# Kernel optimization log

Hardware: AMD Instinct MI355X
Metric: run time of the kernel (lower is better)

Reference implementation:

```python
import math
import jax, jax.numpy as jnp
from jax import lax
import numpy as np

D_MODEL = 1024
BATCH = 8
SEQ = 4096
DEPTH = 4

GRID_W = 64
CTX_LEN = 256
EPS = 1e-6

MLA_HEADS = 4
MLA_Q_LORA = 256
MLA_KV_LORA = 128
MLA_NOPE = 128
MLA_ROPE = 64
MLA_V = 128
MLA_WIDTH = MLA_HEADS * MLA_V
MLA_SCALE = (MLA_NOPE + MLA_ROPE) ** -0.5
ROPE_BASE = 10000.0
Q_BLOCK = 128

CM_GROUPS = 4
CM_WIDTH = 256
CM_GROUP_DIM = CM_WIDTH // CM_GROUPS
CM_CHUNK = 128

SSD_WIDTH = 256
SSD_HEAD_DIM = 64
SSD_HEADS = SSD_WIDTH // SSD_HEAD_DIM
SSD_GROUPS = 2
SSD_STATE = 128
SSD_CONV = 3
SSD_CHUNK = 128
SSD_CONV_DIM = SSD_WIDTH + 2 * SSD_GROUPS * SSD_STATE

MIX_WIDTH = MLA_WIDTH + CM_WIDTH + SSD_WIDTH
D_FF = 4 * D_MODEL

IN_PARTS = [MLA_Q_LORA, MLA_KV_LORA, MLA_ROPE, 2 * CM_WIDTH, SSD_WIDTH, SSD_CONV_DIM, 2 * SSD_HEADS]
IN_WIDTH = sum(IN_PARTS)
IN_SPLIT_IDX = [int(i) for i in np.cumsum(IN_PARTS)[:-1]]


def rmsnorm(x, g):
    xf = x.astype(jnp.float32)
    y = xf * lax.rsqrt(jnp.mean(xf * xf, axis=-1, keepdims=True) + EPS)
    return (y * g.astype(jnp.float32)).astype(x.dtype)


def layernorm(x, g):
    xf = x.astype(jnp.float32)
    mu = jnp.mean(xf, axis=-1, keepdims=True)
    var = jnp.mean(jnp.square(xf - mu), axis=-1, keepdims=True)
    return ((xf - mu) * lax.rsqrt(var + EPS) * g.astype(jnp.float32)).astype(x.dtype)


def modulate(h, shift, scale):
    return h * (1 + scale) + shift


def split_projection(p):
    return jnp.split(p, IN_SPLIT_IDX, axis=-1)


def axial_rope_angles(n_tokens):
    rows_n = n_tokens // GRID_W
    row = jnp.repeat(jnp.arange(rows_n, dtype=jnp.float32), GRID_W)
    col = jnp.tile(jnp.arange(GRID_W, dtype=jnp.float32), rows_n)
    axis_dim = MLA_ROPE // 2
    inv_freq = ROPE_BASE ** (-jnp.arange(0, axis_dim, 2, dtype=jnp.float32) / axis_dim)
    return row[:, None] * inv_freq, col[:, None] * inv_freq


def rotate_half(x, ang):
    x1, x2 = jnp.split(x, 2, axis=-1)
    cos = jnp.cos(ang)[None, :, None, :].astype(x.dtype)
    sin = jnp.sin(ang)[None, :, None, :].astype(x.dtype)
    return jnp.concatenate([x1 * cos - x2 * sin, x1 * sin + x2 * cos], axis=-1)


def apply_axial_rope(x, ang_row, ang_col):
    xr, xc = jnp.split(x, 2, axis=-1)
    return jnp.concatenate([rotate_half(xr, ang_row), rotate_half(xc, ang_col)], axis=-1)


def mla_q(x_q, g_q, w_uq):
    b, l, _ = x_q.shape
    q = (rmsnorm(x_q, g_q) @ w_uq).reshape(b, l, MLA_HEADS, MLA_NOPE + MLA_ROPE)
    return q[..., :MLA_NOPE], q[..., MLA_NOPE:]


def mla_kv(x_kv, x_kr, g_kv, w_ukv):
    b, l, _ = x_kv.shape
    kv = (rmsnorm(x_kv, g_kv) @ w_ukv).reshape(b, l, MLA_HEADS, MLA_NOPE + MLA_V)
    return kv[..., :MLA_NOPE], x_kr[:, :, None, :], kv[..., MLA_NOPE:]


def join_heads(nope, rope):
    rope = jnp.broadcast_to(rope, nope.shape[:-1] + (MLA_ROPE,))
    return jnp.concatenate([nope, rope], axis=-1)


def softmax_attend(q, k, v):
    s = jnp.einsum('bqhd,bkhd->bhqk', q, k).astype(jnp.float32) * MLA_SCALE
    p = jax.nn.softmax(s, axis=-1).astype(v.dtype)
    return jnp.einsum('bhqk,bkhd->bqhd', p, v)


def blocked_attention(q, k, v):
    b, l, h, d = q.shape
    nb = l // Q_BLOCK
    qb = q.reshape(b, nb, Q_BLOCK, h, d).transpose(1, 0, 2, 3, 4)
    o = lax.map(lambda blk: softmax_attend(blk, k, v), qb)
    return o.transpose(1, 0, 2, 3, 4).reshape(b, l, h * v.shape[-1])


def chunk_token_mlp(x_cm, g_norm, w_s, b_s):
    b, l, _ = x_cm.shape
    u, v = jnp.split(jax.nn.gelu(x_cm), 2, axis=-1)
    v = layernorm(v, g_norm).reshape(b, l // CM_CHUNK, CM_CHUNK, CM_GROUPS, CM_GROUP_DIM)
    v = jnp.einsum('gts,bcsgd->bctgd', w_s, v) + b_s.T[:, :, None]
    return u * v.reshape(b, l, CM_WIDTH)


def depthwise_conv(x, w, bias):
    ch = x.shape[-1]
    y = lax.conv_general_dilated(x, w[:, None, :], window_strides=(1,),
                                 padding=[(SSD_CONV // 2, SSD_CONV // 2)],
                                 dimension_numbers=('NWC', 'WIO', 'NWC'),
                                 feature_group_count=ch)
    return y + bias


def segsum(a):
    t = a.shape[-1]
    x = jnp.broadcast_to(a[..., None], a.shape + (t,))
    x = jnp.where(jnp.tril(jnp.ones((t, t), dtype=bool), -1), x, 0.0)
    xs = jnp.cumsum(x, axis=-2)
    return jnp.where(jnp.tril(jnp.ones((t, t), dtype=bool), 0), xs, -jnp.inf)


def ssd_chunked_scan(x, a, bm, cm, init_state, want_y):
    b, l, h, p = x.shape
    nc = l // SSD_CHUNK
    x = x.reshape(b, nc, SSD_CHUNK, h, p)
    bm = bm.reshape(b, nc, SSD_CHUNK, h, -1)
    cm = cm.reshape(b, nc, SSD_CHUNK, h, -1)
    a = a.reshape(b, nc, SSD_CHUNK, h).transpose(0, 3, 1, 2)
    a_cum = jnp.cumsum(a, axis=-1)
    decay_to_end = jnp.exp(a_cum[..., -1:] - a_cum).transpose(0, 2, 3, 1)[..., None]
    chunk_states = jnp.einsum('bclhn,bclhp->bchpn', bm * decay_to_end, x)
    states = jnp.concatenate([init_state[:, None], chunk_states], axis=1)
    chunk_decay = jnp.exp(segsum(jnp.pad(a_cum[..., -1], ((0, 0), (0, 0), (1, 0)))))
    states = jnp.einsum('bhzc,bchpn->bzhpn', chunk_decay, states)
    final_state = states[:, -1]
    if not want_y:
        return None, final_state
    scores = jnp.einsum('bclhn,bcshn->bhcls', cm, bm) * jnp.exp(segsum(a))
    y_diag = jnp.einsum('bhcls,bcshp->bclhp', scores, x)
    decay_from_start = jnp.exp(a_cum).transpose(0, 2, 3, 1)[..., None]
    y_off = jnp.einsum('bclhn,bchpn->bclhp', cm * decay_from_start, states[:, :-1])
    return (y_diag + y_off).reshape(b, l, h, p), final_state


def flip_seq(t, rev):
    return jnp.flip(t, axis=1) if rev else t


def ssd_mixer(z, xbc, dt_raw, conv_w, conv_b, dt_bias, a_log, d_skip, g_norm, init_states, want_y):
    b, l, _ = xbc.shape
    f32 = jnp.float32
    xbc = jax.nn.silu(depthwise_conv(xbc, conv_w, conv_b)).astype(f32)
    xs, bm, cm = jnp.split(xbc, [SSD_WIDTH, SSD_WIDTH + SSD_GROUPS * SSD_STATE], axis=-1)
    xs = xs.reshape(b, l, SSD_HEADS, SSD_HEAD_DIM)
    rep = SSD_HEADS // SSD_GROUPS
    bm = jnp.repeat(bm.reshape(b, l, SSD_GROUPS, SSD_STATE), rep, axis=2)
    cm = jnp.repeat(cm.reshape(b, l, SSD_GROUPS, SSD_STATE), rep, axis=2)
    dt = jax.nn.softplus(dt_raw.astype(f32).reshape(b, l, 2, SSD_HEADS) + dt_bias.astype(f32))
    a = -jnp.exp(a_log.astype(f32))
    d = d_skip.astype(f32)
    ys, finals = [], []
    for direction in range(2):
        rev = direction == 1
        dt_d = flip_seq(dt[:, :, direction], rev)
        x_d = flip_seq(xs, rev)
        y_d, fin = ssd_chunked_scan(x_d * dt_d[..., None], dt_d * a[direction],
                                    flip_seq(bm, rev), flip_seq(cm, rev),
                                    init_states[direction].astype(f32), want_y)
        finals.append(fin)
        if want_y:
            ys.append(flip_seq(y_d, rev) + d[direction][:, None] * xs)
    final_states = jnp.stack(finals)
    if not want_y:
        return None, final_states
    y = (ys[0] + ys[1]).reshape(b, l, SSD_WIDTH).astype(z.dtype)
    return rmsnorm(y * jax.nn.silu(z), g_norm), final_states


def sq_relu_mlp(h, w1, w2):
    return jnp.square(jax.nn.relu(h @ w1)) @ w2


def setup_inputs(seed: int = 0) -> dict:
    key = jax.random.key(seed)
    ks = jax.random.split(key, 32)
    f32 = jnp.float32

    def nrm(k, shape, scale):
        return jax.random.normal(k, shape, f32) * scale

    def gain(k, shape):
        return 1.0 + 0.05 * jax.random.normal(k, shape, f32)

    dt0 = jnp.exp(jax.random.uniform(ks[20], (DEPTH, 2, SSD_HEADS), f32, math.log(1e-3), math.log(1e-1)))
    return {
        'x': nrm(ks[0], (BATCH, SEQ, D_MODEL), 1.0),
        'c': nrm(ks[1], (BATCH, D_MODEL), 1.0),
        'ctx': nrm(ks[2], (BATCH, CTX_LEN, D_MODEL), 1.0),
        'c_ctx': nrm(ks[3], (D_MODEL,), 1.0),
        'w_ada': nrm(ks[4], (DEPTH, D_MODEL, 6 * D_MODEL), 0.5 * D_MODEL ** -0.5),
        'b_ada': nrm(ks[5], (DEPTH, 6 * D_MODEL), 0.02),
        'g_pre_mix': gain(ks[6], (DEPTH, D_MODEL)),
        'g_post_mix': gain(ks[7], (DEPTH, D_MODEL)),
        'g_pre_ff': gain(ks[8], (DEPTH, D_MODEL)),
        'g_post_ff': gain(ks[9], (DEPTH, D_MODEL)),
        'w_in': nrm(ks[10], (DEPTH, D_MODEL, IN_WIDTH), D_MODEL ** -0.5),
        'g_q': gain(ks[11], (DEPTH, MLA_Q_LORA)),
        'w_uq': nrm(ks[12], (DEPTH, MLA_Q_LORA, MLA_HEADS * (MLA_NOPE + MLA_ROPE)), MLA_Q_LORA ** -0.5),
        'g_kv': gain(ks[13], (DEPTH, MLA_KV_LORA)),
        'w_ukv': nrm(ks[14], (DEPTH, MLA_KV_LORA, MLA_HEADS * (MLA_NOPE + MLA_V)), MLA_KV_LORA ** -0.5),
        'cm_norm_g': gain(ks[15], (DEPTH, CM_WIDTH)),
        'cm_w_s': nrm(ks[16], (DEPTH, CM_GROUPS, CM_CHUNK, CM_CHUNK), CM_CHUNK ** -0.5),
        'cm_b_s': 1.0 + nrm(ks[17], (DEPTH, CM_GROUPS, CM_CHUNK), 0.02),
        'ssd_conv_w': nrm(ks[18], (DEPTH, SSD_CONV, SSD_CONV_DIM), SSD_CONV ** -0.5),
        'ssd_conv_b': nrm(ks[19], (DEPTH, SSD_CONV_DIM), 0.02),
        'ssd_dt_bias': dt0 + jnp.log(-jnp.expm1(-dt0)),
        'ssd_a_log': jnp.log(jax.random.uniform(ks[21], (DEPTH, 2, SSD_HEADS), f32, 1.0, 16.0)),
        'ssd_d': gain(ks[22], (DEPTH, 2, SSD_HEADS)),
        'ssd_norm_g': gain(ks[23], (DEPTH, SSD_WIDTH)),
        'w_out': nrm(ks[24], (DEPTH, MIX_WIDTH, D_MODEL), MIX_WIDTH ** -0.5),
        'w_ff1': nrm(ks[25], (DEPTH, D_MODEL, D_FF), D_MODEL ** -0.5),
        'w_ff2': nrm(ks[26], (DEPTH, D_FF, D_MODEL), D_FF ** -0.5),
    }


def reference(x, c, ctx, c_ctx, w_ada, b_ada, g_pre_mix, g_post_mix, g_pre_ff, g_post_ff,
              w_in, g_q, w_uq, g_kv, w_ukv, cm_norm_g, cm_w_s, cm_b_s,
              ssd_conv_w, ssd_conv_b, ssd_dt_bias, ssd_a_log, ssd_d, ssd_norm_g,
              w_out, w_ff1, w_ff2):
    b, n_lat, _ = x.shape
    n_ctx = ctx.shape[1]
    ang_row, ang_col = axial_rope_angles(n_lat)
# ... rest of the reference not shown
```

## Files before the change

kernel.hip:

```cpp
#include <hip/hip_runtime.h>
#include <hip/hip_cooperative_groups.h>
#include <cstdio>
namespace cg = cooperative_groups;

#define DI __device__ __forceinline__
typedef unsigned short u16;
using bf16x8 = __attribute__((ext_vector_type(8))) short;
using s16x4 = __attribute__((ext_vector_type(4))) short;
using f32x16 = __attribute__((ext_vector_type(16))) float;
using u32x4 = __attribute__((ext_vector_type(4))) unsigned;
using u32x2 = __attribute__((ext_vector_type(2))) unsigned;
using f32x4 = __attribute__((ext_vector_type(4))) float;
typedef __bf16 bf2_t __attribute__((ext_vector_type(2)));
typedef float f2_t __attribute__((ext_vector_type(2)));
#define MFMA(a, b, c) __builtin_amdgcn_mfma_f32_32x32x16_bf16((a), (b), (c), 0, 0, 0)

constexpr int NB = 8, SEQ = 4096, CTX = 256, SP = 4352, T = NB * SP, D = 1024, DFF = 4096;
constexpr int NIN = 1992, NINP = 2048, NCH = 34, DEPTH = 4;
constexpr int NTHR = 512;
constexpr int VT = 256;
constexpr int VSMEM = 75 * 1024;
constexpr int SMEM_BYTES = 2 * VSMEM;
constexpr float EPS = 1e-6f;
constexpr int CNT_STRIDE = 160;
// ... 580 lines not shown
DI void ssd_dt_arrays(const Params& p, int layer, int row0, int hh, int t, float* arr) {
  float* dt0 = arr;
  float* dt1 = arr + 128;
  float* c0 = arr + 256;
  float* s1 = arr + 384;
  float* a0 = arr + 512;
  float* a1 = arr + 640;
  const float d0 = softplus_f(p.dtraw[(size_t)(row0 + t) * 8 + hh] + p.dt_bias[layer * 8 + hh]);
  const float d1 = softplus_f(p.dtraw[(size_t)(row0 + t) * 8 + 4 + hh] + p.dt_bias[layer * 8 + 4 + hh]);
  dt0[t] = d0;
  dt1[t] = d1;
  a0[t] = -d0 * __expf(p.a_log[layer * 8 + hh]);
  a1[t] = -d1 * __expf(p.a_log[layer * 8 + 4 + hh]);
}
DI float wave_incl_prefix(float x, int lane) {
#pragma unroll
  for (int o = 1; o < 64; o <<= 1) {
    float y = __shfl_up(x, o);
    if (lane >= o) x += y;
  }
  return x;
}
DI void ssd_cum_arrays(int t, float* arr) {
  float* c0 = arr + 256;
  float* s1 = arr + 384;
  const float* a0 = arr + 512;
  const float* a1 = arr + 640;
  const int lane = t & 63, w = t >> 6;
  const float x0 = a0[t], o0 = a0[t ^ 64], x1 = a1[t], o1 = a1[t ^ 64];
  const float tot_o0 = wave_sum(o0), tot_o1 = wave_sum(o1), tot_x1 = wave_sum(x1);
  float p0 = wave_incl_prefix(x0, lane);
  float p1 = wave_incl_prefix(x1, lane);
  if (w == 1) p0 += tot_o0;
  float sf = tot_x1 - p1 + x1;
  if (w == 0) sf += tot_o1;
  c0[t] = p0;
  s1[t] = sf;
}

DI void ssd_s1_tasks(const Params& p, int layer, char* smem, int tb, int te, int stp) {
  const int ftid = ltid(), vb = ftid >> 8, tid = ftid & 255;
  u16* xsT0 = (u16*)(smem + vb * VSMEM);
  u16* xsT1 = xsT0 + 64 * 136;
  u16* BT = xsT1 + 64 * 136;
  float* arr = (float*)(BT + 128 * 136);
  float* w0 = arr + 768;
  float* w1 = w0 + 128;
  const int lane = tid & 63, wid = tid >> 6, r = lane & 31, h = lane >> 5;
  for (int t0 = tb; t0 < te; t0 += stp) {
    const int task = t0 + vb;
    const int hh = task & 3, bc = task >> 2, c = bc % NCH, b = bc / NCH;
    const int g = hh >> 1;
    const int row0 = bc * 128;
    const bool cPrev = (c != 0 && c != 32), cNext = (c != 31 && c != 33);
    __syncthreads();
    if (tid < 128) ssd_dt_arrays(p, layer, row0, hh, tid, arr);
    __syncthreads();
    if (tid < 128) ssd_cum_arrays(tid, arr);
    __syncthreads();
    if (tid < 128) {
      const float* dt0 = arr;
      const float* dt1 = arr + 128;
      const float* c0 = arr + 256;
      const float* s1 = arr + 384;
      w0[tid] = __expf(c0[127] - c0[tid]) * dt0[tid];
      w1[tid] = __expf(s1[0] - s1[tid]) * dt1[tid];
      if (tid == 0) {
        p.atot[((size_t)bc * 2 + 0) * 4 + hh] = c0[127];
        p.atot[((size_t)bc * 2 + 1) * 4 + hh] = s1[0];
      }
    }
    __syncthreads();
    conv_stage<4>(p, layer, row0, hh * 64, tid & 7, tid >> 3, cPrev, cNext, [&](int t, const float (&v)[8]) {
      const float f0 = w0[t], f1 = w1[t];
      const int cp = tid & 7;
#pragma unroll
      for (int e = 0; e < 8; ++e) {
        xsT0[(cp * 8 + e) * 136 + t] = f2bf(v[e] * f0);
        xsT1[(cp * 8 + e) * 136 + t] = f2bf(v[e] * f1);
      }
    });
    conv_stage<8>(p, layer, row0, 256 + g * 128, tid & 15, tid >> 4, cPrev, cNext, [&](int t, const float (&v)[8]) {
      const int cp = tid & 15;
#pragma unroll
      for (int e = 0; e < 8; ++e) BT[(cp * 8 + e) * 136 + t] = f2bf(v[e]);
    });
    __syncthreads();
#pragma unroll
    for (int d = 0; d < 2; ++d) {
      const u16* xsT = d ? xsT1 : xsT0;
#pragma unroll
      for (int pb = 0; pb < 2; ++pb) {
        f32x16 acc;
#pragma unroll
        for (int e = 0; e < 16; ++e) acc[e] = 0.f;
#pragma unroll
        for (int kk = 0; kk < 8; ++kk) {
          bf16x8 a = *(const bf16x8*)(xsT + (pb * 32 + r) * 136 + kk * 16 + h * 8);
          bf16x8 bb = *(const bf16x8*)(BT + (wid * 32 + r) * 136 + kk * 16 + h * 8);
          acc = MFMA(a, bb, acc);
        }
        float* dst = p.CS + ((((size_t)bc * 2 + d) * 4 + hh) * 64 + pb * 32) * 128 + wid * 32 + r;
#pragma unroll
        for (int e = 0; e < 16; ++e) dst[(size_t)crow(e, h) * 128] = acc[e];
      }
    }
  }
}

DI void ssd_scan_phase(const Params& p) {
  const int total = NB * 2 * 4 * 8192;
  for (int idx = lbid() * NTHR + ltid(); idx < total; idx += gridDim.x * NTHR) {
    const int e = idx & 8191, hh = (idx >> 13) & 3, d = (idx >> 15) & 1, b = idx >> 16;
    float st = 0.f;
#pragma unroll 2
    for (int i = 0; i < NCH; ++i) {
      int c;
      if (d == 0) c = i < 2 ? 32 + i : i - 2;
      else c = i < 2 ? 33 - i : 33 - i;
      const size_t bc = (size_t)b * NCH + c;
      float* ptr = p.CS + ((bc * 2 + d) * 4 + hh) * 8192 + e;
      const float v = *ptr;
      const float dec = __expf(p.atot[(bc * 2 + d) * 4 + hh]);
      *ptr = st;
      st = dec * st + v;
    }
  }
}

template <int G>
DI float ssd_s3_group(const Params& p, int layer, int bc, bool cPrev, bool cNext, u16* Bg, u16* xsT, float* arr, int tid) {
  f32x16 y[4];
#pragma unroll
  for (int i = 0; i < 4; ++i)
#pragma unroll
    for (int e = 0; e < 16; ++e) y[i][e] = 0.f;
  const int lane = tid & 63, wid = tid >> 6, r = lane & 31, h = lane >> 5;
  const int l = wid * 32 + r;
  const int row0 = bc * 128;
  __syncthreads();
  ssd_dt_arrays(p, layer, row0, 2 * G + (tid >> 7), tid & 127, arr + (tid >> 7) * 768);
  const ConvW cwc = load_convw(p, layer, 512 + G * 128 + (tid & 15) * 8);
#pragma unroll 1
  for (int i = 0; i < 8; ++i) {
    const int id = tid + VT * i, t = id >> 4, cp = id & 15;
    float v[8];
    conv8(p, cwc, row0 + t, 512 + G * 128 + cp * 8, cPrev || t > 0, cNext || t < 127, v);
    *(bf16x8*)(Bg + t * 136 + cp * 8) = pack8(v[0], v[1], v[2], v[3], v[4], v[5], v[6], v[7]);
  }
  const ConvW cwx = load_convw(p, layer, G * 128 + (tid & 15) * 8);
#pragma unroll 1
  for (int i = 0; i < 8; ++i) {
    const int id = tid + VT * i, t = id >> 4, cp = id & 15;
    float v[8];
    conv8(p, cwx, row0 + t, G * 128 + cp * 8, cPrev || t > 0, cNext || t < 127, v);
#pragma unroll
    for (int e = 0; e < 8; ++e) xsT[(cp * 8 + e) * 136 + t] = f2bf(v[e]);
  }
  __syncthreads();
  ssd_cum_arrays(tid & 127, arr + (tid >> 7) * 768);
  bf16x8 cf[8];
#pragma unroll
  for (int kk = 0; kk < 8; ++kk) cf[kk] = *(const bf16x8*)(Bg + l * 136 + kk * 16 + h * 8);
  __syncthreads();
  const ConvW cwb = load_convw(p, layer, 256 + G * 128 + (tid & 15) * 8);
#pragma unroll 1
  for (int i = 0; i < 8; ++i) {
    const int id = tid + VT * i, t = id >> 4, cp = id & 15;
    float v[8];
    conv8(p, cwb, row0 + t, 256 + G * 128 + cp * 8, cPrev || t > 0, cNext || t < 127, v);
    *(bf16x8*)(Bg + t * 136 + cp * 8) = pack8(v[0], v[1], v[2], v[3], v[4], v[5], v[6], v[7]);
  }
  __syncthreads();
  float ss = 0.f;
#pragma unroll 1
  for (int hd2 = 0; hd2 < 2; ++hd2) {
    const int hh = 2 * G + hd2;
    const float* ah = arr + hd2 * 768;
    const float c0l = ah[256 + l], s1l = ah[384 + l];
    f32x16 y[2];
#pragma unroll
    for (int i = 0; i < 2; ++i)
#pragma unroll
      for (int e = 0; e < 16; ++e) y[i][e] = 0.f;
#pragma unroll 1
    for (int sb = 0; sb < 4; ++sb) {
      f32x16 gt;
#pragma unroll
      for (int e = 0; e < 16; ++e) gt[e] = 0.f;
#pragma unroll
      for (int kk = 0; kk < 8; ++kk) {
        bf16x8 a = *(const bf16x8*)(Bg + (sb * 32 + r) * 136 + kk * 16 + h * 8);
        gt = MFMA(a, cf[kk], gt);
      }
      f32x16 wv;
      if (sb != wid) {
        const float ref = sb < wid ? c0l : s1l;
        const float* cumv = ah + (sb < wid ? 256 : 384) + sb * 32 + 4 * h;
        const float* dtv = ah + (sb < wid ? 0 : 128) + sb * 32 + 4 * h;
#pragma unroll
        for (int q4 = 0; q4 < 4; ++q4) {
          const f32x4 cv = *(const f32x4*)(cumv + 8 * q4), dv = *(const f32x4*)(dtv + 8 * q4);
#pragma unroll
          for (int k = 0; k < 4; ++k) wv[4 * q4 + k] = gt[4 * q4 + k] * (__expf(ref - cv[k]) * dv[k]);
        }
      } else {
#pragma unroll
        for (int q4 = 0; q4 < 4; ++q4) {
          const int s4 = sb * 32 + 8 * q4 + 4 * h;
          const f32x4 c0v = *(const f32x4*)(ah + 256 + s4), d0v = *(const f32x4*)(ah + s4);
          const f32x4 s1v = *(const f32x4*)(ah + 384 + s4), d1v = *(const f32x4*)(ah + 128 + s4);
#pragma unroll
          for (int k = 0; k < 4; ++k) {
            const int s = s4 + k;
            const float a0 = (l >= s) ? (c0l - c0v[k]) : -1e30f;
            const float a1 = (l <= s) ? (s1l - s1v[k]) : -1e30f;
            wv[4 * q4 + k] = gt[4 * q4 + k] * (__expf(a0) * d0v[k] + __expf(a1) * d1v[k]);
          }
          __builtin_amdgcn_sched_barrier(0);
        }
      }
      bf16x8 wp0 = pack8(wv[0], wv[1], wv[2], wv[3], wv[4], wv[5], wv[6], wv[7]);
      bf16x8 wp1 = pack8(wv[8], wv[9], wv[10], wv[11], wv[12], wv[13], wv[14], wv[15]);
#pragma unroll
      for (int pb = 0; pb < 2; ++pb) {
        const u16* xrow = xsT + (hd2 * 64 + pb * 32 + r) * 136 + sb * 32 + 4 * h;
        s16x4 lo0 = *(const s16x4*)(xrow), hi0 = *(const s16x4*)(xrow + 8);
        s16x4 lo1 = *(const s16x4*)(xrow + 16), hi1 = *(const s16x4*)(xrow + 24);
        bf16x8 a0 = __builtin_shufflevector(lo0, hi0, 0, 1, 2, 3, 4, 5, 6, 7);
        bf16x8 a1 = __builtin_shufflevector(lo1, hi1, 0, 1, 2, 3, 4, 5, 6, 7);
        y[pb] = MFMA(a0, wp0, y[pb]);
        y[pb] = MFMA(a1, wp1, y[pb]);
      }
    }
#pragma unroll 1
    for (int d = 0; d < 2; ++d) {
      const float el = __expf(d == 0 ? c0l : s1l);
#pragma unroll
      for (int pb = 0; pb < 2; ++pb) {
        const float* srow = p.CS + ((((size_t)bc * 2 + d) * 4 + hh) * 64 + pb * 32 + r) * 128 + h * 8;
        f32x16 tmp;
#pragma unroll
        for (int e = 0; e < 16; ++e) tmp[e] = 0.f;
#pragma unroll
        for (int kk = 0; kk < 8; ++kk) {
          f32x4 s0 = *(const f32x4*)(srow + kk * 16), s1 = *(const f32x4*)(srow + kk * 16 + 4);
          bf16x8 a = pack8(s0.x, s0.y, s0.z, s0.w, s1.x, s1.y, s1.z, s1.w);
          tmp = MFMA(a, cf[kk], tmp);
        }
#pragma unroll
        for (int e = 0; e < 16; ++e) y[pb][e] += el * tmp[e];
      }
    }
    const float dsk = p.ssd_d[layer * 8 + hh] + p.ssd_d[layer * 8 + 4 + hh];
#pragma unroll
    for (int pb = 0; pb < 2; ++pb) {
#pragma unroll
      for (int q4 = 0; q4 < 4; ++q4) {
        const int cl = hd2 * 64 + pb * 32 + 8 * q4 + 4 * h;
        const int ch0 = G * 128 + cl;
        u32x2 zw = *(const u32x2*)(p.P + (size_t)(row0 + l) * NINP + 960 + ch0);
        f32x4 o;
        o.x = (y[pb][4 * q4] + dsk * bf2f(xsT[(cl + 0) * 136 + l])) * silu_f(bflo(zw.x));
        o.y = (y[pb][4 * q4 + 1] + dsk * bf2f(xsT[(cl + 1) * 136 + l])) * silu_f(bfhi(zw.x));
        o.z = (y[pb][4 * q4 + 2] + dsk * bf2f(xsT[(cl + 2) * 136 + l])) * silu_f(bflo(zw.y));
        o.w = (y[pb][4 * q4 + 3] + dsk * bf2f(xsT[(cl + 3) * 136 + l])) * silu_f(bfhi(zw.y));
        ss += o.x * o.x + o.y * o.y + o.z * o.z + o.w * o.w;
        *(f32x4*)(p.ytmp + (size_t)(row0 + l) * 256 + ch0) = o;
      }
    }
  }
  return ss;
}

DI void ssd_s3_tasks(const Params& p, int layer, char* smem) {
  const int ftid = ltid(), vb = ftid >> 8, tid = ftid & 255;
  u16* Bg = (u16*)(smem + vb * VSMEM);
  u16* xsT = Bg + 128 * 136;
  float* arr = (float*)(xsT + 128 * 136);
  const int lane = tid & 63, wid = tid >> 6, r = lane & 31, h = lane >> 5;
  const int l = wid * 32 + r;
  for (int t0 = lbid() * 2; t0 < NB * NCH; t0 += gridDim.x * 2) {
    const int bc = t0 + vb, c = bc % NCH;
    const int row0 = bc * 128;
    const bool cPrev = (c != 0 && c != 32), cNext = (c != 31 && c != 33);
    float ss = ssd_s3_group<0>(p, layer, bc, cPrev, cNext, Bg, xsT, arr, tid);
    ss += ssd_s3_group<1>(p, layer, bc, cPrev, cNext, Bg, xsT, arr, tid);
    ss += __shfl_xor(ss, 32);
    const float rstd = rsqrtf(ss * (1.f / 256.f) + EPS);
    const float* gn = p.ssd_norm_g + layer * 256;
#pragma unroll 4
    for (int i = 0; i < 32; ++i) {
      const int ch0 = (i >> 2) * 32 + 8 * (i & 3) + 4 * h;
      f32x4 v = *(const f32x4*)(p.ytmp + (size_t)(row0 + l) * 256 + ch0);
      f32x4 gv = *(const f32x4*)(gn + ch0);
      u32x2 w;
      w.x = pack2(v.x * rstd * gv.x, v.y * rstd * gv.y);
      w.y = pack2(v.z * rstd * gv.z, v.w * rstd * gv.w);
      *(u32x2*)(p.H + (size_t)(row0 + l) * D + 768 + ch0) = w;
    }
  }
}

constexpr int QREG = 6;
DI void attn_qk(const u16* Ks, const bf16x8 (&qf)[QREG], const u16* qs, f32x16 (&st)[2], int r, int h) {
#pragma unroll
  for (int kb = 0; kb < 2; ++kb)
#pragma unroll
    for (int e = 0; e < 16; ++e) st[kb][e] = 0.f;
  const u16* kp = Ks + r * 200 + h * 8;
#pragma unroll
  for (int kk = 0; kk < 12; ++kk) {
    bf16x8 k0 = *(const bf16x8*)(kp + kk * 16);
    bf16x8 k1 = *(const bf16x8*)(kp + 32 * 200 + kk * 16);
    bf16x8 q;
    if (kk < QREG) q = qf[kk];
    else q = *(const bf16x8*)(qs + (kk - QREG) * 512);
    st[0] = MFMA(k0, q, st[0]);
    st[1] = MFMA(k1, q, st[1]);
  }
}
DI void attn_softmax(f32x16 (&st)[2], f32x16 (&o)[4], bf16x8 (&pf)[4], float& m_run, float& l_run, float sc) {
  float mx = st[0][0];
#pragma unroll
  for (int kb = 0; kb < 2; ++kb)
#pragma unroll
    for (int e = 0; e < 16; ++e) mx = fmaxf(mx, st[kb][e]);
  mx = fmaxf(mx, __shfl_xor(mx, 32));
  const float m_new = fmaxf(m_run, mx * sc);
  const float alpha = __builtin_amdgcn_exp2f(m_run - m_new);
  m_run = m_new;
  float ls = 0.f;
#pragma unroll
  for (int kb = 0; kb < 2; ++kb)
#pragma unroll
    for (int e = 0; e < 16; ++e) {
      float pv = __builtin_amdgcn_exp2f(fmaf(st[kb][e], sc, -m_new));
      ls += pv;
      st[kb][e] = pv;
    }
  l_run = l_run * alpha + ls;
  if (__builtin_amdgcn_ballot_w64(alpha != 1.f) != 0ull) {
#pragma unroll
    for (int i = 0; i < 4; ++i)
#pragma unroll
      for (int e = 0; e < 16; ++e) o[i][e] *= alpha;
  }
#pragma unroll
  for (int ks = 0; ks < 4; ++ks) {
    const int kb = ks >> 1, s2 = ks & 1;
    pf[ks] = pack8(st[kb][8 * s2], st[kb][8 * s2 + 1], st[kb][8 * s2 + 2], st[kb][8 * s2 + 3], st[kb][8 * s2 + 4],
                   st[kb][8 * s2 + 5], st[kb][8 * s2 + 6], st[kb][8 * s2 + 7]);
  }
}
DI void attn_pv(const u16* Vs, const bf16x8 (&pf)[4], f32x16 (&o)[4], int r, int h) {
#pragma unroll
  for (int ks = 0; ks < 4; ++ks) {
#pragma unroll
    for (int db = 0; db < 4; ++db) {
      bf16x8 a = *(const bf16x8*)(Vs + (db * 32 + r) * 72 + ks * 16 + 8 * h);
      o[db] = MFMA(a, pf[ks], o[db]);
    }
  }
}

DI void attn_tasks(const Params& p, char* smem) {
  u16* Ks = (u16*)smem;
  u16* Vs0 = Ks + 64 * 200;
  const int tid = ltid(), lane = tid & 63, wid = __builtin_amdgcn_readfirstlane(tid >> 6), r = lane & 31, h = lane >> 5;
  const bool late = wid >= 4;
  u16* qs = Vs0 + 2 * 128 * 72 + wid * (11 * 512) + lane * 8;
  const float sc = 0.07216878364870322f * 1.4426950408889634f;
  for (int task = lbid(); task < NB * 4 * 17; task += gridDim.x) {
    int b, hd, qt;
    if (task < 512) {
      qt = task & 15; hd = (task >> 4) & 3; b = task >> 6;
    } else {
      const int t2 = task - 512;
      qt = 16; hd = t2 & 3; b = t2 >> 2;
    }
    const int koff = (qt < 16) ? 0 : SEQ;
    const int nkt = ((qt < 16) ? SP : CTX) / 64;
    const int qrow = b * SP + qt * 256 + wid * 32 + r;
    bf16x8 qf[QREG];
#pragma unroll
    for (int kk = 0; kk < QREG; ++kk) qf[kk] = *(const bf16x8*)(p.Q + (size_t)qrow * 768 + hd * 192 + kk * 16 + h * 8);
#pragma unroll
    for (int kk = QREG; kk < 12; ++kk)
      *(bf16x8*)(qs + (kk - QREG) * 512) = *(const bf16x8*)(p.Q + (size_t)qrow * 768 + hd * 192 + kk * 16 + h * 8);
    f32x16 o[4];
#pragma unroll
    for (int i = 0; i < 4; ++i)
#pragma unroll
      for (int e = 0; e < 16; ++e) o[i][e] = 0.f;
    bf16x8 pf[4];
#pragma unroll
    for (int i = 0; i < 4; ++i)
#pragma unroll
      for (int e = 0; e < 8; ++e) pf[i][e] = 0;
    float m_run = -1e30f, l_run = 0.f;
    u32x4 kn[2], kr[1], vv[2];
    const u16* knb = p.Kn + ((size_t)(b * SP + koff) + (tid >> 4)) * 512 + hd * 128 + (tid & 15) * 8;
    const u16* krb = p.Kr + ((size_t)(b * SP + koff) + (tid >> 3)) * 64 + (tid & 7) * 8;
    const u16* vb = p.Vt + ((size_t)(b * 4 + hd) * 128 + (tid >> 3)) * SP + koff + (tid & 7) * 8;
#pragma unroll
    for (int i = 0; i < 2; ++i) kn[i] = *(const u32x4*)(knb + (size_t)(32 * i) * 512);
    kr[0] = *(const u32x4*)(krb);
#pragma unroll
    for (int i = 0; i < 2; ++i) vv[i] = *(const u32x4*)(vb + (size_t)(64 * i) * SP);
    for (int kt = 0; kt < nkt; ++kt) {
      u16* Vs = Vs0 + (kt & 1) * (128 * 72);
      __syncthreads();
#pragma unroll
      for (int i = 0; i < 2; ++i) *(u32x4*)(Ks + ((tid >> 4) + 32 * i) * 200 + (tid & 15) * 8) = kn[i];
      *(u32x4*)(Ks + (tid >> 3) * 200 + 128 + (tid & 7) * 8) = kr[0];
#pragma unroll
      for (int i = 0; i < 2; ++i) {
        u16* dst = Vs + ((tid >> 3) + 64 * i) * 72 + ((tid & 7) >> 1) * 16 + ((tid & 7) & 1) * 4;
        *(u32x2*)dst = u32x2{vv[i].x, vv[i].y};
        *(u32x2*)(dst + 8) = u32x2{vv[i].z, vv[i].w};
      }
      __syncthreads();
      {
        const size_t ko = (size_t)(kt + 1 < nkt ? kt + 1 : kt) * 64;
#pragma unroll
        for (int i = 0; i < 2; ++i) kn[i] = *(const u32x4*)(knb + (ko + 32 * i) * 512);
        kr[0] = *(const u32x4*)(krb + ko * 64);
#pragma unroll
        for (int i = 0; i < 2; ++i) vv[i] = *(const u32x4*)(vb + (size_t)(64 * i) * SP + ko);
      }
      __builtin_amdgcn_sched_barrier(0);
      if (late && kt > 0) attn_pv(Vs0 + ((kt - 1) & 1) * (128 * 72), pf, o, r, h);
      {
        f32x16 st[2];
        attn_qk(Ks, qf, qs, st, r, h);
        attn_softmax(st, o, pf, m_run, l_run, sc);
      }
      if (!late) attn_pv(Vs, pf, o, r, h);
    }
    if (late) attn_pv(Vs0 + ((nkt - 1) & 1) * (128 * 72), pf, o, r, h);
    const float ltot = l_run + __shfl_xor(l_run, 32);
    const float inv = 1.f / ltot;
    u16* orow = p.H + (size_t)qrow * D + hd * 128;
#pragma unroll
    for (int db = 0; db < 4; ++db)
#pragma unroll
      for (int q4 = 0; q4 < 4; ++q4) {
        u32x2 w;
        w.x = pack2(o[db][4 * q4] * inv, o[db][4 * q4 + 1] * inv);
        w.y = pack2(o[db][4 * q4 + 2] * inv, o[db][4 * q4 + 3] * inv);
        *(u32x2*)(orow + db * 32 + 8 * q4 + 4 * h) = w;
      }
  }
}

constexpr int NPHASE = 2 + DEPTH * 6;

DI void conv_item_ffn(const Params& p, int layer, int q, char* smem) {
#pragma unroll 1
  for (int u = 0; u < 8; ++u) {
    const int tile = q * 8 + u;
    if (tile < 1024) conv_tile(p.w_ff1 + (size_t)layer * D * DFF, D, DFF, p.wt_ff1, nullptr, tile >> 6, tile & 63, smem);
    else conv_tile(p.w_ff2 + (size_t)layer * DFF * D, DFF, D, p.wt_ff2, nullptr, (tile - 1024) >> 4, (tile - 1024) & 15, smem);
  }
}
DI void conv_item_mix(const Params& p, int layer, int q, char* smem) {
#pragma unroll 1
  for (int u = 0; u < 8; ++u) {
    int tile = q * 8 + u;
    if (tile < 512) { conv_tile(p.w_in + (size_t)layer * D * NIN, D, NIN, p.wt_in, nullptr, tile >> 5, tile & 31, smem); continue; }
    tile -= 512;
    if (tile < 48) { conv_tile(p.w_uq + (size_t)layer * 256 * 768, 256, 768, p.wt_uq, p.g_q + layer * 256, tile / 12, tile % 12, smem); continue; }
    tile -= 48;
    if (tile < 32) { conv_tile(p.w_ukv + (size_t)layer * 128 * 1024, 128, 1024, p.wt_ukv, p.g_kv + layer * 128, tile >> 4, tile & 15, smem); continue; }
    tile -= 32;
    if (tile < 256) { conv_tile(p.w_out + (size_t)layer * D * D, D, D, p.wt_out, nullptr, tile >> 4, tile & 15, smem); continue; }
    tile -= 256;
    for (int i = ltid(); i < 4096; i += NTHR) p.wsb[tile * 4096 + i] = f2bf(p.cm_w_s[(size_t)layer * 65536 + tile * 4096 + i]);
  }
}

DI void run_phase(const Params& p, int ph, char* smem) {
  if (ph == 0) { prologue_phase(p, smem); return; }
  const int MT = T / 256;
  auto noT = [](int, int, u32x4) {};
  auto neverT = [](int) { return false; };
  if (ph == 1) {
    ew_phase(p, 0, 0);
    for (int q = lbid(); q < 108; q += gridDim.x) conv_item_mix(p, 0, q, smem);
    return;
  }
  const int layer = (ph - 2) / 6, sub = (ph - 2) % 6;
  const bool last = layer == DEPTH - 1;
  switch (sub) {
    case 0: {
      for (int it = 0;; ++it) {
        const int t = xcd_tile(it, MT * 8);
        if (t < 0) break;
        const int tm = t >> 3, tn = t & 7;
        gemm_tile<false>(
            p.H, D, p.wt_in, D, D, tm * 256, tn * 256, smem,
            [&](int mb, int nb, f32x16& acc, int r, int h) {
              if (nb == 1984) {
                f32x4 v = {acc[0], acc[1], acc[2], acc[3]};
                *(f32x4*)(p.dtraw + (size_t)(mb + r) * 8 + 4 * h) = v;
              }
            },
            [&](int row, int col, u32x4 v) { *(u32x4*)(p.P + (size_t)row * NINP + col) = v; }, noT, neverT);
      }
    } break;
    case 1: {
      int* wq = p.cnt + (2 * DEPTH + layer) * CNT_STRIDE;
      int* sh = (int*)(smem + SMEM_BYTES - 16);
      for (;;) {
        __syncthreads();
        if (ltid() == 0) *sh = __hip_atomic_fetch_add(wq, 1, __ATOMIC_RELAXED, __HIP_MEMORY_SCOPE_AGENT);
        __syncthreads();
        const int q = *sh;
        if (q >= 544 + 136 + 408 + 544) break;
        if (q < 544) ssd_s1_tasks(p, layer, smem, 2 * q, 2 * q + 1, 2);
        else if (q < 680) cm_tasks(p, layer, smem, 2 * (q - 544), 2 * (q - 544) + 1, 2);
        else if (q < 1088) qkv_tasks(p, smem, q - 680, q - 679, 0, 0, 1);
        else qkv_tasks(p, smem, 0, 0, q - 1088, q - 1087, 1);
      }
    } break;
    case 2: ssd_scan_phase(p); break;
    case 3: {
      attn_tasks(p, smem);
      ssd_s3_tasks(p, layer, smem);
    } break;
    case 4: {
      int* cnt = p.cnt + (2 * layer) * CNT_STRIDE;
      for (int it = 0;; ++it) {
        const int t = xcd_tile(it, MT * 4, last ? 4 : 0);
        if (t < 0) break;
        const int tm = t >> 2, tn = t & 3;
        gemm_tile<false>(
            p.H, D, p.wt_out, D, D, tm * 256, tn * 256, smem, [](int, int, f32x16&, int, int) {},
            [&](int row, int col, u32x4 v) { st_wt(p.Y + (size_t)row * D + col, v); }, noT, neverT);
        tile_done(cnt, tm);
      }
      ew_consume(p, cnt, 4, layer, 1, last, 256, [&](int q) { conv_item_ffn(p, layer, q, smem); }, smem);
    } break;
    case 5: {
      int* cnt1 = p.cnt + (3 * DEPTH + layer) * CNT_STRIDE;
      for (int it = 0;; ++it) {
        const int t = xcd_tile(it, MT * 16, last ? 16 : 0);
        if (t < 0) break;
        const int tm = t >> 4, tn = t & 15;
        gemm_tile<false>(
            p.H, D, p.wt_ff1, D, D, tm * 256, tn * 256, smem,
            [](int, int, f32x16& acc, int, int) {
#pragma unroll
              for (int e = 0; e < 16; ++e) {
                float v = fmaxf(acc[e], 0.f);
                acc[e] = v * v;
              }
            },
            [&](int row, int col, u32x4 v) { st_wt(p.Hd + (size_t)row * DFF + col, v); }, noT, neverT);
        tile_done(cnt1, tm);
      }
      int* cnt = p.cnt + (2 * layer + 1) * CNT_STRIDE;
      for (int it = 0;; ++it) {
        const int t = xcd_tile(it, MT * 4, last ? 4 : 0);
        if (t < 0) break;
        const int tm = t >> 2, tn = t & 3;
        if (ltid() == 0) {
          while (__hip_atomic_load(cnt1 + tm, __ATOMIC_ACQUIRE, __HIP_MEMORY_SCOPE_AGENT) < 16) __builtin_amdgcn_s_sleep(4);
        }
        __syncthreads();
        gemm_tile<false>(
            p.Hd, DFF, p.wt_ff2, DFF, DFF, tm * 256, tn * 256, smem, [](int, int, f32x16&, int, int) {},
            [&](int row, int col, u32x4 v) { st_wt(p.F + (size_t)row * D + col, v); }, noT, neverT);
        tile_done(cnt, tm);
      }
      if (last) ew_consume(p, cnt, 4, DEPTH, 2, true, 0, [](int) {}, smem);
      else ew_consume(p, cnt, 4, layer + 1, 0, false, 108, [&](int q) { conv_item_mix(p, layer + 1, q, smem); }, smem);
    } break;
  }
}

__global__ void __launch_bounds__(NTHR, 2) mega_kernel(Params p, int ph_begin, int ph_end) {
  extern __shared__ __attribute__((aligned(16))) char smem[];
  cg::grid_group grid = cg::this_grid();
  for (int ph = ph_begin; ph < ph_end; ++ph) {
    run_phase(p, ph, smem);
    if (ph + 1 < ph_end) grid.sync();
  }
}

extern "C" void kernel_launch(void* const* d_in, const int* in_sizes, int n_in, void* d_out, int out_size, void* d_ws,
                              size_t ws_size, hipStream_t stream) {
  Params p{};
  const float* const* in = (const float* const*)d_in;
  p.x = in[0]; p.c = in[1]; p.ctx = in[2]; p.c_ctx = in[3]; p.w_ada = in[4]; p.b_ada = in[5];
  p.g_pre_mix = in[6]; p.g_post_mix = in[7]; p.g_pre_ff = in[8]; p.g_post_ff = in[9]; p.w_in = in[10];
  p.g_q = in[11]; p.w_uq = in[12]; p.g_kv = in[13]; p.w_ukv = in[14]; p.cm_norm_g = in[15]; p.cm_w_s = in[16];
  p.cm_b_s = in[17]; p.conv_w = in[18]; p.conv_b = in[19]; p.dt_bias = in[20]; p.a_log = in[21]; p.ssd_d = in[22];
  p.ssd_norm_g = in[23]; p.w_out = in[24]; p.w_ff1 = in[25]; p.w_ff2 = in[26];
  p.out = (float*)d_out;
  char* ws = (char*)d_ws;
  size_t off = 0;
  auto take = [&](size_t bytes) { char* q = ws + off; off += (bytes + 255) & ~(size_t)255; return q; };
  p.wt_in = (u16*)take((size_t)NINP * D * 2);
  p.wt_uq = (u16*)take((size_t)768 * 256 * 2);
  p.wt_ukv = (u16*)take((size_t)1024 * 128 * 2);
  p.wt_out = (u16*)take((size_t)D * D * 2);
  p.wt_ff1 = (u16*)take((size_t)DFF * D * 2);
  p.wt_ff2 = (u16*)take((size_t)D * DFF * 2);
  p.wsb = (u16*)take((size_t)4 * 128 * 128 * 2);
  p.mod = (float*)take((size_t)DEPTH * 9 * 6144 * 4);
  p.ropetab = (float*)take((size_t)64 * 16 * 2 * 4);
  p.atot = (float*)take((size_t)NB * NCH * 2 * 4 * 4);
  p.xctx = (float*)take((size_t)NB * CTX * D * 4);
  char* r1 = take((size_t)T * DFF * 2);
  p.Hd = (u16*)r1;
  p.Y = (u16*)r1;
  {
    size_t o2 = 0;
    p.P = (u16*)(r1 + o2); o2 += (size_t)T * NINP * 2;
    p.Q = (u16*)(r1 + o2); o2 += (size_t)T * 768 * 2;
    p.Kn = (u16*)(r1 + o2); o2 += (size_t)T * 512 * 2;
    p.Kr = (u16*)(r1 + o2); o2 += (size_t)T * 64 * 2;
    p.Vt = (u16*)(r1 + o2); o2 += (size_t)NB * 4 * 128 * SP * 2;
    p.dtraw = (float*)(r1 + o2); o2 += (size_t)T * 8 * 4;
  }
  p.H = (u16*)take((size_t)T * D * 2);
  p.CS = (float*)take((size_t)NB * NCH * 2 * 4 * 8192 * 4);
  p.F = (u16*)p.CS;
  p.ytmp = (float*)take((size_t)T * 256 * 4);
  p.cnt = (int*)take((size_t)4 * DEPTH * CNT_STRIDE * 4);
  if (off > ws_size) {
    fprintf(stderr, "workspace too small: need %zu have %zu\n", off, ws_size);
    return;
  }
  static int grid_blocks = 0;
  if (!grid_blocks) {
    int dev = 0, cus = 0, per_cu = 0;
    hipGetDevice(&dev);
    hipDeviceGetAttribute(&cus, hipDeviceAttributeMultiprocessorCount, dev);
    hipFuncSetAttribute((const void*)mega_kernel, hipFuncAttributeMaxDynamicSharedMemorySize, SMEM_BYTES);
    hipOccupancyMaxActiveBlocksPerMultiprocessor(&per_cu, mega_kernel, NTHR, SMEM_BYTES);
    if (per_cu < 1) per_cu = 1;
    if (per_cu > 1) per_cu = 1;
    grid_blocks = cus * per_cu;
  }
  int pb = 0, pe = NPHASE;
  void* args[] = {&p, &pb, &pe};
  hipError_t e = hipLaunchCooperativeKernel((void*)mega_kernel, dim3(grid_blocks), dim3(NTHR), args, SMEM_BYTES, stream);
  if (e != hipSuccess) fprintf(stderr, "cooperative launch failed: %s (grid %d)\n", hipGetErrorString(e), grid_blocks);
}
```

Measured before the change: 8.527 ms.

## Double-buffer attention K/V tiles with one barrier and keep all Q in registers

The attention loop now double-buffers both the K and V tiles in LDS, prefetching two tiles ahead into registers and writing the next tile while the current one is computed. This leaves one __syncthreads per iteration instead of two. The staggered late-wave PV scheduling is dropped in favour of a uniform QK-softmax-PV order. Q fragments are held entirely in registers (QREG 12), so the LDS copy of Q goes away at the cost of higher register pressure and possibly lower occupancy.

```diff
diff --git a/kernel.hip b/kernel.hip
--- a/kernel.hip
+++ b/kernel.hip
@@ -906,7 +906,7 @@
   }
 }
 
-constexpr int QREG = 6;
+constexpr int QREG = 12;
 DI void attn_qk(const u16* Ks, const bf16x8 (&qf)[QREG], const u16* qs, f32x16 (&st)[2], int r, int h) {
 #pragma unroll
   for (int kb = 0; kb < 2; ++kb)
@@ -969,11 +969,10 @@
 }
 
 DI void attn_tasks(const Params& p, char* smem) {
-  u16* Ks = (u16*)smem;
-  u16* Vs0 = Ks + 64 * 200;
+  u16* Ks0 = (u16*)smem;
+  u16* Vs0 = Ks0 + 2 * 64 * 200;
   const int tid = ltid(), lane = tid & 63, wid = __builtin_amdgcn_readfirstlane(tid >> 6), r = lane & 31, h = lane >> 5;
-  const bool late = wid >= 4;
-  u16* qs = Vs0 + 2 * 128 * 72 + wid * (11 * 512) + lane * 8;
+  u16* qs = Vs0 + 2 * 128 * 72 + wid * ((12 - QREG) * 512) + lane * 8;
   const float sc = 0.07216878364870322f * 1.4426950408889634f;
   for (int task = lbid(); task < NB * 4 * 17; task += gridDim.x) {
     int b, hd, qt;
@@ -997,52 +996,48 @@
     for (int i = 0; i < 4; ++i)
 #pragma unroll
       for (int e = 0; e < 16; ++e) o[i][e] = 0.f;
-    bf16x8 pf[4];
-#pragma unroll
-    for (int i = 0; i < 4; ++i)
-#pragma unroll
-      for (int e = 0; e < 8; ++e) pf[i][e] = 0;
     float m_run = -1e30f, l_run = 0.f;
     u32x4 kn[2], kr[1], vv[2];
     const u16* knb = p.Kn + ((size_t)(b * SP + koff) + (tid >> 4)) * 512 + hd * 128 + (tid & 15) * 8;
     const u16* krb = p.Kr + ((size_t)(b * SP + koff) + (tid >> 3)) * 64 + (tid & 7) * 8;
     const u16* vb = p.Vt + ((size_t)(b * 4 + hd) * 128 + (tid >> 3)) * SP + koff + (tid & 7) * 8;
-#pragma unroll
-    for (int i = 0; i < 2; ++i) kn[i] = *(const u32x4*)(knb + (size_t)(32 * i) * 512);
-    kr[0] = *(const u32x4*)(krb);
-#pragma unroll
-    for (int i = 0; i < 2; ++i) vv[i] = *(const u32x4*)(vb + (size_t)(64 * i) * SP);
+#define ALOAD(ko_)                                                                               \
+  {                                                                                              \
+    _Pragma("unroll") for (int i = 0; i < 2; ++i) kn[i] = *(const u32x4*)(knb + ((ko_) + 32 * i) * 512); \
+    kr[0] = *(const u32x4*)(krb + (ko_) * 64);                                                   \
+    _Pragma("unroll") for (int i = 0; i < 2; ++i) vv[i] = *(const u32x4*)(vb + (size_t)(64 * i) * SP + (ko_)); \
+  }
+#define AWRITE(buf_)                                                                             \
+  {                                                                                              \
+    u16* Kw = Ks0 + (buf_) * (64 * 200);                                                         \
+    u16* Vw = Vs0 + (buf_) * (128 * 72);                                                         \
+    _Pragma("unroll") for (int i = 0; i < 2; ++i) *(u32x4*)(Kw + ((tid >> 4) + 32 * i) * 200 + (tid & 15) * 8) = kn[i]; \
+    *(u32x4*)(Kw + (tid >> 3) * 200 + 128 + (tid & 7) * 8) = kr[0];                              \
+    _Pragma("unroll") for (int i = 0; i < 2; ++i) {                                              \
+      u16* dst = Vw + ((tid >> 3) + 64 * i) * 72 + ((tid & 7) >> 1) * 16 + ((tid & 7) & 1) * 4;  \
+      *(u32x2*)dst = u32x2{vv[i].x, vv[i].y};                                                    \
+      *(u32x2*)(dst + 8) = u32x2{vv[i].z, vv[i].w};                                              \
+    }                                                                                            \
+  }
+    ALOAD((size_t)0);
+    AWRITE(0);
+    ALOAD((size_t)64);
     for (int kt = 0; kt < nkt; ++kt) {
-      u16* Vs = Vs0 + (kt & 1) * (128 * 72);
       __syncthreads();
-#pragma unroll
-      for (int i = 0; i < 2; ++i) *(u32x4*)(Ks + ((tid >> 4) + 32 * i) * 200 + (tid & 15) * 8) = kn[i];
-      *(u32x4*)(Ks + (tid >> 3) * 200 + 128 + (tid & 7) * 8) = kr[0];
-#pragma unroll
-      for (int i = 0; i < 2; ++i) {
-        u16* dst = Vs + ((tid >> 3) + 64 * i) * 72 + ((tid & 7) >> 1) * 16 + ((tid & 7) & 1) * 4;
-        *(u32x2*)dst = u32x2{vv[i].x, vv[i].y};
-        *(u32x2*)(dst + 8) = u32x2{vv[i].z, vv[i].w};
-      }
-      __syncthreads();
+      if (kt + 1 < nkt) AWRITE((kt + 1) & 1);
       {
-        const size_t ko = (size_t)(kt + 1 < nkt ? kt + 1 : kt) * 64;
-#pragma unroll
-        for (int i = 0; i < 2; ++i) kn[i] = *(const u32x4*)(knb + (ko + 32 * i) * 512);
-        kr[0] = *(const u32x4*)(krb + ko * 64);
-#pragma unroll
-        for (int i = 0; i < 2; ++i) vv[i] = *(const u32x4*)(vb + (size_t)(64 * i) * SP + ko);
+        const size_t ko = (size_t)(kt + 2 < nkt ? kt + 2 : nkt - 1) * 64;
+        ALOAD(ko);
       }
       __builtin_amdgcn_sched_barrier(0);
-      if (late && kt > 0) attn_pv(Vs0 + ((kt - 1) & 1) * (128 * 72), pf, o, r, h);
-      {
-        f32x16 st[2];
-        attn_qk(Ks, qf, qs, st, r, h);
-        attn_softmax(st, o, pf, m_run, l_run, sc);
-      }
-      if (!late) attn_pv(Vs, pf, o, r, h);
-    }
-    if (late) attn_pv(Vs0 + ((nkt - 1) & 1) * (128 * 72), pf, o, r, h);
+      f32x16 st[2];
+      bf16x8 pf[4];
+      attn_qk(Ks0 + (kt & 1) * (64 * 200), qf, qs, st, r, h);
+      attn_softmax(st, o, pf, m_run, l_run, sc);
+      attn_pv(Vs0 + (kt & 1) * (128 * 72), pf, o, r, h);
+    }
+#undef ALOAD
+#undef AWRITE
     const float ltot = l_run + __shfl_xor(l_run, 32);
     const float inv = 1.f / ltot;
     u16* orow = p.H + (size_t)qrow * D + hd * 128;
```

Result: no change. 8.449 ms (-0.9%).
